# Kernel tuning notes

Hardware: AMD Instinct MI355X
Metric: run time of the kernel (lower is better)

Reference implementation:

```python
import math
import jax, jax.numpy as jnp
from jax import lax

D_MODEL = 1024
BATCH = 8
SEQ = 8192
DEPTH = 4
DEC_BATCH = 8
DEC_SEQ = 64
PAST_LEN = 1024

CHUNK = 64
N_META = 16
N_HEADS = 8
HEAD_DIM = 64
HD2 = 2 * HEAD_DIM
ATTN_WIDTH = N_HEADS * HD2
N_BUCKETS = 32
MAX_DISTANCE = 128
POOL_WINDOWS = (2, 4, 8, 16)
N_POOL_GROUPS = len(POOL_WINDOWS)
POOL_GROUP = D_MODEL // N_POOL_GROUPS
POOL_STATE = max(POOL_WINDOWS) - 1
D_FF = 4 * D_MODEL
N_ATTN_LAYERS = (DEPTH + 1) // 2
N_POOL_LAYERS = DEPTH // 2
Q_BLOCK = 128
EPS = 1e-6
SUBLN_EPS = 1e-5
NEG_INF = -1e30


def rms_norm(x, g, eps=EPS):
    xf = x.astype(jnp.float32)
    y = xf * lax.rsqrt(jnp.mean(xf * xf, axis=-1, keepdims=True) + eps)
    return (y * g.astype(jnp.float32)).astype(x.dtype)


def t5_bucket(rel):
    nb = N_BUCKETS // 2
    max_exact = nb // 2
    ret = jnp.where(rel > 0, nb, 0)
    n = jnp.abs(rel)
    nf = jnp.maximum(n, 1).astype(jnp.float32)
    large = max_exact + (jnp.log(nf / max_exact) / math.log(MAX_DISTANCE / max_exact)
                         * (nb - max_exact)).astype(jnp.int32)
    large = jnp.minimum(large, nb - 1)
    return ret + jnp.where(n < max_exact, n, large)


def rel_bias(q_pos, k_pos, table):
    bucket = t5_bucket(k_pos[None, :] - q_pos[:, None])
    return jnp.transpose(table[bucket].astype(jnp.float32), (2, 0, 1))


def diff_lambda(lq1, lk1, lq2, lk2, lam_init):
    f32 = lambda a: a.astype(jnp.float32)
    return (jnp.exp(jnp.sum(f32(lq1) * f32(lk1))) - jnp.exp(jnp.sum(f32(lq2) * f32(lk2)))
            + lam_init)


def qkv_proj(h, w_qkv):
    B, L, _ = h.shape
    qkv = jnp.einsum('bld,de->ble', h, w_qkv).reshape(B, L, 3, N_HEADS, HD2)
    return qkv[:, :, 0], qkv[:, :, 1], qkv[:, :, 2]


def diff_attend(q, k, v, bias, mask, lam, subln_g, lam_init):
    scale = HEAD_DIM ** -0.5
    s1 = jnp.einsum('bqhd,bkhd->bhqk', q[..., :HEAD_DIM], k[..., :HEAD_DIM]).astype(jnp.float32) * scale + bias
    s2 = jnp.einsum('bqhd,bkhd->bhqk', q[..., HEAD_DIM:], k[..., HEAD_DIM:]).astype(jnp.float32) * scale + bias
    s1 = jnp.where(mask, s1, NEG_INF)
    s2 = jnp.where(mask, s2, NEG_INF)
    p = jax.nn.softmax(s1, axis=-1) - lam * jax.nn.softmax(s2, axis=-1)
    o = jnp.einsum('bhqk,bkhd->bqhd', p.astype(v.dtype), v)
    o = rms_norm(o, subln_g, SUBLN_EPS) * (1.0 - lam_init)
    B, Lq = q.shape[:2]
    return o.reshape(B, Lq, ATTN_WIDTH)


def attend_rows(q, k_new, v_new, prev_k, prev_v, prev_pos, pos0, lam, subln_g, lam_init, rel_table):
    B, L = q.shape[:2]
    P = prev_k.shape[1]
    k_all = jnp.concatenate([jnp.broadcast_to(prev_k, (B,) + prev_k.shape[1:]), k_new], axis=1)
    v_all = jnp.concatenate([jnp.broadcast_to(prev_v, (B,) + prev_v.shape[1:]), v_new], axis=1)
    k_pos = jnp.concatenate([prev_pos.astype(jnp.int32), pos0 + jnp.arange(L, dtype=jnp.int32)])
    k_chunk = jnp.concatenate([jnp.full((P,), -1, jnp.int32), jnp.arange(L, dtype=jnp.int32) // CHUNK])

    def block(q_blk, start):
        idx = start + jnp.arange(q_blk.shape[1], dtype=jnp.int32)
        mask = k_chunk[None, :] <= (idx // CHUNK)[:, None]
        bias = rel_bias(pos0 + idx, k_pos, rel_table)
        return diff_attend(q_blk, k_all, v_all, bias, mask, lam, subln_g, lam_init)

    if L > Q_BLOCK:
        nblk = L // Q_BLOCK
        qb = q.reshape(B, nblk, Q_BLOCK, N_HEADS, HD2).swapaxes(0, 1)
        o = lax.map(lambda a: block(a[0], a[1] * Q_BLOCK), (qb, jnp.arange(nblk, dtype=jnp.int32)))
        return o.swapaxes(0, 1).reshape(B, L, ATTN_WIDTH)
    return block(q, 0)


def pool_mix(ext, n_prev, w_pool, scale):
    B, T, _ = ext.shape
    h = ext[:, n_prev:]
    L = T - n_prev
    c = jnp.cumsum(ext.astype(jnp.float32), axis=1)
    cnt = jnp.arange(1, T + 1, dtype=jnp.float32)[None, :, None]
    means = []
    for g, w in enumerate(POOL_WINDOWS):
        cg = c[..., g * POOL_GROUP:(g + 1) * POOL_GROUP]
        lower = jnp.pad(cg, ((0, 0), (w, 0), (0, 0)))[:, :T]
        means.append((cg - lower) / jnp.minimum(cnt, w))
    pooled = jnp.concatenate(means, axis=-1)[:, n_prev:]
    d = (pooled - h.astype(jnp.float32)).astype(ext.dtype).reshape(B, L, N_POOL_GROUPS, POOL_GROUP)
    y = jnp.einsum('blgc,gce->blge', d, w_pool).reshape(B, L, D_MODEL)
    return y * scale


def sq_relu_mlp(h, w_up, w_down):
    u = jnp.einsum('bld,df->blf', h, w_up)
    return jnp.einsum('blf,fd->bld', jnp.square(jax.nn.relu(u)), w_down)


def trunk(x, prev_k, prev_v, prev_pos, pos0, pool_prev, state_only_last,
          rel_table, norm_mix_pre, norm_mix_post, norm_ffn_pre, norm_ffn_post,
          w_qkv, lambda_q1, lambda_k1, lambda_q2, lambda_k2, subln_g, w_o,
          w_pool, pool_scale, w_up, w_down):
    ks, vs, tails = [], [], []
    for i in range(DEPTH):
        h = rms_norm(x, norm_mix_pre[i])
        last_state_only = state_only_last and i == DEPTH - 1
        if i % 2 == 0:
            a = i // 2
            q, k, v = qkv_proj(h, w_qkv[a])
            ks.append(k)
            vs.append(v)
            if last_state_only:
                break
            lam_init = 0.8 - 0.6 * math.exp(-0.3 * i)
            lam = diff_lambda(lambda_q1[a], lambda_k1[a], lambda_q2[a], lambda_k2[a], lam_init)
            o = attend_rows(q, k, v, prev_k[a], prev_v[a], prev_pos, pos0, lam, subln_g[a], lam_init, rel_table)
            y = jnp.einsum('ble,ed->bld', o, w_o[a])
        else:
            p = i // 2
            prev = pool_prev[p]
            ext = jnp.concatenate([jnp.broadcast_to(prev, (h.shape[0],) + prev.shape[1:]), h], axis=1)
            tails.append(ext[:, -POOL_STATE:])
            if last_state_only:
                break
            y = pool_mix(ext, prev.shape[1], w_pool[p], pool_scale[p])
        x = x + rms_norm(y, norm_mix_post[i])
        x = x + rms_norm(sq_relu_mlp(rms_norm(x, norm_ffn_pre[i]), w_up[i], w_down[i]), norm_ffn_post[i])
    return x, ks, vs, tails


def setup_inputs(seed: int = 0) -> dict:
    key = jax.random.key(seed)
    ks = jax.random.split(key, 24)
    n = lambda k, s, sc: jax.random.normal(k, s, jnp.float32) * sc
    return {
        "x_prompt": n(ks[0], (BATCH, SEQ, D_MODEL), 1.0),
        "x_sample": n(ks[1], (DEC_BATCH, DEC_SEQ, D_MODEL), 1.0),
        "cache_k": n(ks[2], (N_ATTN_LAYERS, DEC_BATCH, PAST_LEN, N_HEADS, HD2), 1.0),
        "cache_v": n(ks[3], (N_ATTN_LAYERS, DEC_BATCH, PAST_LEN, N_HEADS, HD2), 1.0),
        "state_pool": n(ks[4], (N_POOL_LAYERS, DEC_BATCH, POOL_STATE, D_MODEL), 1.0),
        "meta_tokens": n(ks[5], (N_META, D_MODEL), 1.0),
        "rel_bias_table": n(ks[6], (N_BUCKETS, N_HEADS), 0.5),
        "norm_mix_pre": 1.0 + n(ks[7], (DEPTH, D_MODEL), 0.05),
        "norm_mix_post": 1.0 + n(ks[8], (DEPTH, D_MODEL), 0.05),
        "norm_ffn_pre": 1.0 + n(ks[9], (DEPTH, D_MODEL), 0.05),
        "norm_ffn_post": 1.0 + n(ks[10], (DEPTH, D_MODEL), 0.05),
        "w_qkv": n(ks[11], (N_ATTN_LAYERS, D_MODEL, 3 * ATTN_WIDTH), D_MODEL ** -0.5),
        "lambda_q1": n(ks[12], (N_ATTN_LAYERS, HEAD_DIM), 0.1),
        "lambda_k1": n(ks[13], (N_ATTN_LAYERS, HEAD_DIM), 0.1),
        "lambda_q2": n(ks[14], (N_ATTN_LAYERS, HEAD_DIM), 0.1),
        "lambda_k2": n(ks[15], (N_ATTN_LAYERS, HEAD_DIM), 0.1),
        "subln_g": 1.0 + n(ks[16], (N_ATTN_LAYERS, HD2), 0.05),
        "w_o": n(ks[17], (N_ATTN_LAYERS, ATTN_WIDTH, D_MODEL), ATTN_WIDTH ** -0.5),
        "w_pool": n(ks[18], (N_POOL_LAYERS, N_POOL_GROUPS, POOL_GROUP, POOL_GROUP), POOL_GROUP ** -0.5),
        "pool_scale": 1.0 + n(ks[19], (N_POOL_LAYERS, D_MODEL), 0.1),
        "w_up": n(ks[20], (DEPTH, D_MODEL, D_FF), D_MODEL ** -0.5),
        "w_down": n(ks[21], (DEPTH, D_FF, D_MODEL), D_FF ** -0.5),
    }


def reference(x_prompt, x_sample, cache_k, cache_v, state_pool, meta_tokens, rel_bias_table,
              norm_mix_pre, norm_mix_post, norm_ffn_pre, norm_ffn_post, w_qkv,
              lambda_q1, lambda_k1, lambda_q2, lambda_k2, subln_g, w_o, w_pool, pool_scale,
              w_up, w_down):
    weights = (rel_bias_table, norm_mix_pre, norm_mix_post, norm_ffn_pre, norm_ffn_post,
               w_qkv, lambda_q1, lambda_k1, lambda_q2, lambda_k2, subln_g, w_o,
               w_pool, pool_scale, w_up, w_down)
    mdt = meta_tokens.dtype

    empty_kv = [jnp.zeros((1, 0, N_HEADS, HD2), mdt) for _ in range(N_ATTN_LAYERS)]
    empty_pool = [jnp.zeros((1, 0, D_MODEL), mdt) for _ in range(N_POOL_LAYERS)]
    _, meta_k, meta_v, meta_tail = trunk(meta_tokens[None], empty_kv, empty_kv,
                                         jnp.zeros((0,), jnp.int32), 0, empty_pool, True, *weights)

    y_prompt, k_p, v_p, tail_p = trunk(x_prompt, meta_k, meta_v, jnp.arange(N_META, dtype=jnp.int32),
                                       N_META, meta_tail, False, *weights)

    past = cache_k.shape[2]
    bd = x_sample.shape[0]
    prev_k_s = [jnp.concatenate([jnp.broadcast_to(meta_k[a], (bd,) + meta_k[a].shape[1:]), cache_k[a]], axis=1)
                for a in range(N_ATTN_LAYERS)]
    prev_v_s = [jnp.concatenate([jnp.broadcast_to(meta_v[a], (bd,) + meta_v[a].shape[1:]), cache_v[a]], axis=1)
                for a in range(N_ATTN_LAYERS)]
    prev_pos_s = jnp.concatenate([jnp.arange(N_META, dtype=jnp.int32) - N_META,
                                  jnp.arange(past, dtype=jnp.int32)])
    y_sample, k_s, v_s, tail_s = trunk(x_sample, prev_k_s, prev_v_s, prev_pos_s, past,
                                       [state_pool[p] for p in range(N_POOL_LAYERS)], False, *weights)

    bp = x_prompt.shape[0]
    k_prompt = jnp.stack([jnp.concatenate([jnp.broadcast_to(meta_k[a], (bp,) + meta_k[a].shape[1:]), k_p[a]], axis=1)
                          for a in range(N_ATTN_LAYERS)])
    v_prompt = jnp.stack([jnp.concatenate([jnp.broadcast_to(meta_v[a], (bp,) + meta_v[a].shape[1:]), v_p[a]], axis=1)
                          for a in range(N_ATTN_LAYERS)])
    pool_prompt = jnp.stack(tail_p)
    k_sample = jnp.stack(k_s)
    v_sample = jnp.stack(v_s)
    pool_sample = jnp.stack(tail_s)
    return (y_prompt, y_sample, k_prompt, v_prompt, pool_prompt, k_sample, v_sample, pool_sample)
```

## Files before the change

kernel.hip:

```cpp
#include <hip/hip_runtime.h>
#include <hip/hip_cooperative_groups.h>
#include <hip/hip_bf16.h>
#include <cstdio>
#include <cstdint>
namespace cg = cooperative_groups;
namespace pg8 {
#define PG8_LAS __attribute__((address_space(3)))
typedef unsigned short bf16_t;
typedef short bf16x8 __attribute__((ext_vector_type(8)));
typedef float f32x4 __attribute__((ext_vector_type(4)));
typedef unsigned u32x4 __attribute__((ext_vector_type(4)));
constexpr int BM = 256, BK = 64, HALF = 128, HTB = HALF * BK * 2  , STAGE_BYTES = 8 * HTB, NXCD = 8, WGM = 8;

__host__ __device__ __forceinline__ int lds_byte(int r, int c) { const int st = (r >> 4) * 2 + (c >> 5), rr = r & 15, cc = c & 31, ob = rr * 64 + cc * 2; return st * 1024 + (ob ^ (((ob >> 9) & 1) << 5)); }
__host__ __device__ __forceinline__ void stage_rc(int b, int& R, int& C) { const int st = b / 1024, sb = b % 1024, swz = sb ^ (((sb >> 9) & 1) << 5); R = (st >> 1) * 16 + swz / 64; C = (st & 1) * 32 + (swz % 64) / 2; }
__host__ __device__ __forceinline__ int perm32(int rho) { const int n = rho >> 4, i = rho & 15; return 8 * (i >> 2) + 4 * n + (i & 3); }

struct Unit { int pm, pn; };
struct Gemm { const bf16_t* A; const bf16_t* Bt; int M, N, K, lda, ldb, acs; };

struct StaticOrder {
    int nM, nN, nwg, G, c;
    __host__ __device__ void init(int M, int N, int G_, int c_) { nM = M / BM; nN = N / BM; nwg = nM * nN; G = G_; c = c_; }
    __host__ __device__ bool next(int i, Unit& u) const {
// ... 201 lines not shown
#define ONE_LAUNCH 1
#endif

__device__ __forceinline__ unsigned f2bf(float f) { unsigned u = __builtin_bit_cast(unsigned, f); return (u + 0x7fffu + ((u >> 16) & 1u)) >> 16; }
__device__ __forceinline__ unsigned pk2(float lo, float hi) { return f2bf(lo) | (f2bf(hi) << 16); }
__device__ __forceinline__ float bflo(unsigned w) { return __builtin_bit_cast(float, w << 16); }
__device__ __forceinline__ float bfhi(unsigned w) { return __builtin_bit_cast(float, w & 0xffff0000u); }
__device__ __forceinline__ float wave_sum(float v) {
#pragma unroll
    for (int o = 1; o < 64; o <<= 1) v += __shfl_xor(v, o);
    return v;
}

struct Args { const float* in[22]; float* out; unsigned char* ws; int lo, hi; };
typedef const __attribute__((address_space(4))) Args& ArgsRef;
__device__ __forceinline__ int mk_tid(int wv) { int t; asm volatile("v_mbcnt_lo_u32_b32 %0, -1, 0\n\tv_mbcnt_hi_u32_b32 %0, -1, %0" : "=v"(t)); return wv * 64 + t; }
struct Frame {
    LAS unsigned char* lds; int tid, lane, wave, vcu, G;
    float* out; unsigned char* ws;
};

__device__ __forceinline__ void transpose_item(const float* W, int K, int N, bf16* WT, LAS float* scr, int item, int lane, const float* nscale) {
    const int nblk = N / 32, kb = item / nblk, nb = item % nblk, k0 = 64 * kb, n0 = 32 * nb;
#pragma unroll 8
    for (int i = 0; i < 32; ++i) { const int kk = 2 * i + (lane >> 5); scr[kk * 33 + (lane & 31)] = W[(size_t)(k0 + kk) * N + n0 + (lane & 31)]; }
    asm volatile("s_waitcnt lgkmcnt(0)" ::: "memory");
    const int c = lane & 7;
#pragma unroll
    for (int j = 0; j < 4; ++j) { const int n = (lane >> 3) + 8 * j; const LAS float* s = scr + (8 * c) * 33 + n; const float sc = nscale ? nscale[n0 + n] : 1.f;
        u32x4 o; o.x = pk2(s[0 * 33] * sc, s[1 * 33] * sc); o.y = pk2(s[2 * 33] * sc, s[3 * 33] * sc); o.z = pk2(s[4 * 33] * sc, s[5 * 33] * sc); o.w = pk2(s[6 * 33] * sc, s[7 * 33] * sc);
        *(u32x4*)(WT + (size_t)(n0 + n) * K + k0 + 8 * c) = o; }
    asm volatile("s_waitcnt lgkmcnt(0)" ::: "memory");
}
__device__ __forceinline__ const float* xin_row(ArgsRef A, int row) {
    return row < ROW_S ? A.in[0] + (size_t)row * D : row < ROW_M ? A.in[1] + (size_t)(row - ROW_S) * D : A.in[5] + (size_t)(row - ROW_M) * D;
}
__device__ __forceinline__ float* xres_row(const Frame& F, int row) {
    return row < ROW_S ? F.out + OFF_YP + (size_t)row * D : row < ROW_M ? F.out + OFF_YS + (size_t)(row - ROW_S) * D : (float*)(F.ws + WS_XM) + (size_t)(row - ROW_M) * D;
}
__device__ __forceinline__ void prologue(ArgsRef A, Frame& F) {
    { const int t_ = mk_tid(F.wave); F.tid = t_; F.lane = t_ & 63; }
    LAS float* scr = (LAS float*)(F.lds + F.wave * 16384);
    const int gw = F.vcu * 8 + F.wave, NGW = F.G * 8;
    constexpr int I_QKV = 16 * 96, I_O = 16 * 32, I_UP = 16 * 128, I_DN = 64 * 32, I_PL = 4 * 8;
    constexpr int NITEMS = 2 * I_QKV + 2 * I_O + 4 * I_UP + 4 * I_DN + 8 * I_PL;
    for (int it = gw; it < NITEMS; it += NGW) {
        int r = it;
        if (r < 2 * I_QKV) { const int a = r / I_QKV; transpose_item(A.in[11] + (size_t)a * D * 3072, D, 3072, (bf16*)(F.ws + WS_WQKV) + (size_t)a * 3072 * D, scr, r % I_QKV, F.lane, nullptr); continue; } r -= 2 * I_QKV;
        if (r < 2 * I_O) { const int a = r / I_O; transpose_item(A.in[17] + (size_t)a * D * D, D, D, (bf16*)(F.ws + WS_WO) + (size_t)a * D * D, scr, r % I_O, F.lane, nullptr); continue; } r -= 2 * I_O;
        if (r < 4 * I_UP) { const int i = r / I_UP; transpose_item(A.in[20] + (size_t)i * D * FF, D, FF, (bf16*)(F.ws + WS_WUP) + (size_t)i * D * FF, scr, r % I_UP, F.lane, nullptr); continue; } r -= 4 * I_UP;
        if (r < 4 * I_DN) { const int i = r / I_DN; transpose_item(A.in[21] + (size_t)i * D * FF, FF, D, (bf16*)(F.ws + WS_WDN) + (size_t)i * D * FF, scr, r % I_DN, F.lane, nullptr); continue; } r -= 4 * I_DN;
        { const int pg = r / I_PL; transpose_item(A.in[18] + (size_t)pg * 65536, 256, 256, (bf16*)(F.ws + WS_WPOOL) + (size_t)pg * 65536, scr, r % I_PL, F.lane, A.in[19] + pg * 256); }
    }
    for (int it = gw; it < 32768; it += NGW) {
        const int j = it & 1023, b = (it >> 10) & 7, kv = (it >> 13) & 1, a = it >> 14;
        const float* src = (kv ? A.in[3] : A.in[2]) + ((size_t)(a * 8 + b) * 1024 + j) * D;
        bf16* dst = (bf16*)(F.ws + (kv ? WS_VXS : WS_KXS)) + (size_t)a * KXS_LAYER + (size_t)(b * EXT_S + 16 + j) * D;
#pragma unroll
        for (int q = 0; q < 4; ++q) { const f32x4 v = *(const f32x4*)(src + 4 * F.lane + 256 * q); u32x2 w; w.x = pk2(v.x, v.y); w.y = pk2(v.z, v.w); *(u32x2*)(dst + 4 * F.lane + 256 * q) = w; }
    }
    const float* g = A.in[7];
    for (int row = gw; row < MPAD; row += NGW) {
        bf16* xn = (bf16*)(F.ws + WS_XN) + (size_t)row * D;
        if (row >= ROWS_VALID) {
#pragma unroll
            for (int q = 0; q < 4; ++q) *(u32x2*)(xn + 4 * F.lane + 256 * q) = (u32x2){0u, 0u};
            continue; }
        const float* x = xin_row(A, row); f32x4 v[4]; float ss = 0.f;
#pragma unroll
        for (int q = 0; q < 4; ++q) { v[q] = *(const f32x4*)(x + 4 * F.lane + 256 * q); ss += v[q].x * v[q].x + v[q].y * v[q].y + v[q].z * v[q].z + v[q].w * v[q].w; }
        const float r = 1.0f / sqrtf(wave_sum(ss) * (1.f / D) + EPS);
#pragma unroll
        for (int q = 0; q < 4; ++q) { const f32x4 gg = *(const f32x4*)(g + 4 * F.lane + 256 * q); u32x2 w; w.x = pk2(v[q].x * r * gg.x, v[q].y * r * gg.y); w.y = pk2(v[q].z * r * gg.z, v[q].w * r * gg.w);
            *(u32x2*)(xn + 4 * F.lane + 256 * q) = w; }
    }
}
__device__ __forceinline__ void fin_phase(ArgsRef A, Frame& F, bool from_inputs, const float* gpost, const float* gnext) {
    { const int t_ = mk_tid(F.wave); F.tid = t_; F.lane = t_ & 63; }
    const int gw = F.vcu * 8 + F.wave, NGW = F.G * 8;
    const bf16* YB = (const bf16*)(F.ws + WS_YB);
    for (int row = gw; row < ROWS_VALID; row += NGW) {
        const bf16* y = YB + (size_t)row * D; const float* xi = from_inputs ? xin_row(A, row) : xres_row(F, row); float* xo = xres_row(F, row);
        f32x4 yv[4], xv[4]; float ss = 0.f;
#pragma unroll
        for (int q = 0; q < 4; ++q) { const u32x2 w = *(const u32x2*)(y + 4 * F.lane + 256 * q); yv[q] = (f32x4){bflo(w.x), bfhi(w.x), bflo(w.y), bfhi(w.y)};
            xv[q] = *(const f32x4*)(xi + 4 * F.lane + 256 * q); ss += yv[q].x * yv[q].x + yv[q].y * yv[q].y + yv[q].z * yv[q].z + yv[q].w * yv[q].w; }
        const float r = 1.0f / sqrtf(wave_sum(ss) * (1.f / D) + EPS); float s2 = 0.f;
#pragma unroll
        for (int q = 0; q < 4; ++q) { const f32x4 gg = *(const f32x4*)(gpost + 4 * F.lane + 256 * q); xv[q] = xv[q] + yv[q] * r * gg; *(f32x4*)(xo + 4 * F.lane + 256 * q) = xv[q];
            s2 += xv[q].x * xv[q].x + xv[q].y * xv[q].y + xv[q].z * xv[q].z + xv[q].w * xv[q].w; }
        if (gnext) { const float r2 = 1.0f / sqrtf(wave_sum(s2) * (1.f / D) + EPS); bf16* xn = (bf16*)(F.ws + WS_XN) + (size_t)row * D;
#pragma unroll
            for (int q = 0; q < 4; ++q) { const f32x4 gg = *(const f32x4*)(gnext + 4 * F.lane + 256 * q); u32x2 w; w.x = pk2(xv[q].x * r2 * gg.x, xv[q].y * r2 * gg.y); w.y = pk2(xv[q].z * r2 * gg.z, xv[q].w * r2 * gg.w);
                *(u32x2*)(xn + 4 * F.lane + 256 * q) = w; } }
    }
}
__device__ __forceinline__ f32x2 pool_h(ArgsRef A, const Frame& F, int grp, int b, int t, int col, int p) {
    const bf16* XN = (const bf16*)(F.ws + WS_XN);
    if (t >= 0) { const int row = grp == 0 ? b * 8192 + t : grp == 1 ? ROW_S + b * 64 + t : ROW_M + t; const unsigned w = *(const unsigned*)(XN + (size_t)row * D + col); return (f32x2){bflo(w), bfhi(w)}; }
    if (grp == 0) { const unsigned w = *(const unsigned*)(XN + (size_t)(ROW_M + 16 + t) * D + col); return (f32x2){bflo(w), bfhi(w)}; }
    if (grp == 1) return *(const f32x2*)(A.in[4] + ((size_t)(p * 8 + b) * 15 + 15 + t) * D + col);
    return (f32x2){0.f, 0.f};
}
__device__ __forceinline__ void pool_phase(ArgsRef A, Frame& F, int p) {
    { const int t_ = mk_tid(F.wave); F.tid = t_; F.lane = t_ & 63; }
    bf16* DB = (bf16*)(F.ws + WS_QB);
    const int col = 2 * F.tid, w = 2 << (col >> 8);
    for (int it = F.vcu; it < 2065; it += F.G) {
        int grp, b, t0, nr;
        if (it < 2048) { grp = 0; b = it >> 8; t0 = (it & 255) * 32; nr = 32; } else if (it < 2064) { const int s = it - 2048; grp = 1; b = s >> 1; t0 = (s & 1) * 32; nr = 32; } else { grp = 2; b = 0; t0 = 0; nr = 16; }
        f32x2 sum = {0.f, 0.f};
        for (int j = 1; j < w; ++j) sum += pool_h(A, F, grp, b, t0 - j, col, p);
        for (int t = t0; t < t0 + nr; ++t) {
            const f32x2 cur = pool_h(A, F, grp, b, t, col, p); sum += cur;
            const float inv = 1.0f / (float)(grp == 2 ? min(t + 1, w) : w);
            const int row = grp == 0 ? b * 8192 + t : grp == 1 ? ROW_S + b * 64 + t : ROW_M + t;
            *(unsigned*)(DB + (size_t)row * D + col) = pk2(sum.x * inv - cur.x, sum.y * inv - cur.y);
            sum -= pool_h(A, F, grp, b, t - w + 1, col, p);
            if (grp == 0 && t >= 8177) *(f32x2*)(F.out + OFF_PP + ((size_t)(p * 8 + b) * 15 + (t - 8177)) * D + col) = cur;
            if (grp == 1 && t >= 49) *(f32x2*)(F.out + OFF_PS + ((size_t)(p * 8 + b) * 15 + (t - 49)) * D + col) = cur;
        }
    }
}

namespace att {
constexpr int KSTR = 272;
constexpr int TB = 16384;
constexpr int OFF_K0 = 0, OFF_K1 = TB, OFF_V0 = 2 * TB, OFF_V1 = 3 * TB, OFF_BT = 4 * TB, OFF_GT = OFF_BT + 2048, OFF_Q = 5 * TB, XB = 16384;
static_assert(OFF_BT >= 4 * XB && OFF_GT + 512 <= OFF_Q && OFF_Q + 2 * TB <= 131072, "attention LDS map");
constexpr float THR = 48.0f;
constexpr float NEG = -1e30f;
struct AUnit { const bf16* K; const bf16* V; const bf16* KM; const bf16* VM; const bf16* Q; bf16* O; int P, L, x, h; };
__device__ __forceinline__ float max3f(float a, float b, float c) { float r; asm("v_max3_f32 %0, %1, %2, %3" : "=v"(r) : "v"(a), "v"(b), "v"(c)); return r; }
__device__ __forceinline__ float swapmax(float v) { auto rr = __builtin_amdgcn_permlane32_swap(__float_as_uint(v), __float_as_uint(v), false, false); return fmaxf(__uint_as_float(rr[0]), __uint_as_float(rr[1])); }
__device__ __forceinline__ float swapsum(float v) { auto rr = __builtin_amdgcn_permlane32_swap(__float_as_uint(v), __float_as_uint(v), false, false); return __uint_as_float(rr[0]) + __uint_as_float(rr[1]); }
typedef __bf16 bf16x2_t __attribute__((ext_vector_type(2)));
__device__ __forceinline__ unsigned cvtpk(float lo, float hi) { f32x2 v = {lo, hi}; bf16x2_t b = __builtin_convertvector(v, bf16x2_t); return __builtin_bit_cast(unsigned, b); }
__device__ __forceinline__ s16x4 vtr(const LAS unsigned char* p) { return __builtin_bit_cast(s16x4, __builtin_amdgcn_ds_read_tr16_b64_v4i16((LAS s16x4*)p)); }
__device__ __forceinline__ void glds16(const void* gsrc, unsigned lds_dst) { unsigned keep;
    asm volatile("s_mov_b32 %0, m0\n\ts_mov_b32 m0, %2\n\ts_nop 0\n\tglobal_load_lds_dwordx4 %1, off\n\ts_mov_b32 m0, %0" : "=&s"(keep) : "v"(gsrc), "s"(lds_dst) : "memory"); }
__device__ __forceinline__ bf16x8 pack8(const f32x16& S, int o) {
    u32x4 w; w.x = cvtpk(S[o], S[o + 1]); w.y = cvtpk(S[o + 2], S[o + 3]); w.z = cvtpk(S[o + 4], S[o + 5]); w.w = cvtpk(S[o + 6], S[o + 7]); return __builtin_bit_cast(bf16x8, w);
}

__device__ __forceinline__ void attn_unit(const int wv, LAS unsigned char* lds, const AUnit& u, const float* lq1, const float* lk1, const float* lq2, const float* lk2, const int layer_a, const float* relb, const float* subg) {
    const int tid = mk_tid(wv), lane = tid & 63, wid = wv, mp = wid >> 2, rg = wid & 3, q32 = lane & 31, hi = lane >> 5;
    LAS float* BT = (LAS float*)(lds + OFF_BT); LAS float* GT = (LAS float*)(lds + OFF_GT);
    {
        const float b15 = relb[15 * 8 + u.h];
        if (tid < 448) { const int rel = tid - 192, n = rel < 0 ? -rel : rel;
            int bk = n < 8 ? n : n < 12 ? 8 : n < 16 ? 9 : n < 23 ? 10 : n < 32 ? 11 : n < 46 ? 12 : n < 64 ? 13 : n < 91 ? 14 : 15; if (rel > 0) bk += 16;
            BT[tid] = (relb[bk * 8 + u.h] - b15) * LOG2E; }
        if (tid >= 384) GT[tid - 384] = subg[tid - 384] * (layer_a == 0 ? 0.8f : 0.52928698f);
    }
    const int vrows = min(128, u.L - 128 * u.x);
    const bool active = rg * 32 < vrows;
    const int ch = rg >> 1;
    const int NTw = active ? (u.P + min((2 * u.x + ch + 1) * 64, u.L) + 48) >> 6 : 0;
    const int NT = (u.P + min((2 * u.x + 2) * 64, u.L) + 48) >> 6;
    const int eq0 = u.P + 128 * u.x + rg * 32, eq = eq0 + q32;
    unsigned goff[2];
#pragma unroll
    for (int j = 0; j < 2; ++j) { const int row = wid * 8 + 4 * j + (lane >> 4), x = ((row & 3) << 2) | ((row >> 2) & 3), c = (lane & 15) ^ x; goff[j] = (unsigned)(row * 1024 + u.h * 128 + c * 8); }
    const unsigned ldst = (unsigned)wid * 2048u; const unsigned lds0 = (unsigned)(size_t)lds;
#define ATT_DMA(base, bufoff) do { _Pragma("unroll") for (int j_ = 0; j_ < 2; ++j_) \
        glds16((base) + goff[j_], (unsigned)__builtin_amdgcn_readfirstlane((int)(lds0 + (unsigned)(bufoff) + ldst + j_ * 1024))); } while (0)
#define ATT_ISSUE_K(t, bufoff) do { const bf16* b_ = ((t) == 0 && wid < 2) ? u.KM : u.K + (size_t)(t) * 65536; ATT_DMA(b_, bufoff); } while (0)
#define ATT_ISSUE_V(t, bufoff) do { const bf16* b_ = ((t) == 0 && wid < 2) ? u.VM : u.V + (size_t)(t) * 65536; ATT_DMA(b_, bufoff); } while (0)
#define ATT_WAITBAR() do { asm volatile("s_waitcnt vmcnt(0) lgkmcnt(0)" ::: "memory"); __builtin_amdgcn_s_barrier(); asm volatile("" ::: "memory"); } while (0)
    int koff[4];
    { const int x = ((q32 & 3) << 2) | ((q32 >> 2) & 3);
#pragma unroll
      for (int d0 = 0; d0 < 4; ++d0) koff[d0] = q32 * 256 + (((mp * 8 + 2 * d0 + hi) ^ x) << 4); }
    int vofs[4][2];
    { const int qq = (lane & 15) >> 2, cl = 2 * ((lane >> 4) & 1) + ((lane & 3) >> 1), sub = 8 * (lane & 1);
#pragma unroll
      for (int dvb = 0; dvb < 4; ++dvb)
#pragma unroll
          for (int hf = 0; hf < 2; ++hf) vofs[dvb][hf] = (8 * hf + 4 * hi + qq) * 256 + ((((dvb ^ qq) << 2) | (cl ^ (2 * hf + hi))) << 4) + sub; }
    {
        const bf16* qb_ = u.Q + (size_t)(128 * u.x + wid * 16) * 1024;
#pragma unroll
        for (int j = 0; j < 4; ++j) { const int row = 4 * j + (lane >> 4), x = ((row & 3) << 2) | ((row >> 2) & 3), c = (lane & 15) ^ x;
            glds16(qb_ + row * 1024 + u.h * 128 + c * 8, (unsigned)__builtin_amdgcn_readfirstlane((int)(lds0 + OFF_Q + wid * 4096 + j * 1024))); }
    }
    ATT_ISSUE_K(0, OFF_K0); ATT_ISSUE_V(0, OFF_V0); if (NT > 1) ATT_ISSUE_K(1, OFF_K1);
    ATT_WAITBAR();
    f32x16 O[4];
#pragma unroll
    for (int i = 0; i < 4; ++i)
#pragma unroll
        for (int r = 0; r < 16; ++r) O[i][r] = 0.f;
    float m = 0.f, l = 0.f;
    f32x16 SA0, SA1, SB0, SB1;
    const f32x16 zero16 = {0.f, 0.f, 0.f, 0.f, 0.f, 0.f, 0.f, 0.f, 0.f, 0.f, 0.f, 0.f, 0.f, 0.f, 0.f, 0.f};
#define ATT_SB() __builtin_amdgcn_sched_barrier(0)
#define ATT_QK(S0_, S1_, kbufoff) do { const LAS unsigned char* kb_ = lds + (kbufoff); const LAS unsigned char* qb2_ = lds + OFF_Q + rg * 8192; \
        bf16x8 kfa[4], kfb[4], qfr[4]; \
        _Pragma("unroll") for (int d0 = 0; d0 < 4; ++d0) { kfa[d0] = *(const LAS bf16x8*)(kb_ + koff[d0]); kfb[d0] = *(const LAS bf16x8*)(kb_ + koff[d0] + 8192); qfr[d0] = *(const LAS bf16x8*)(qb2_ + koff[d0]); } \
        ATT_SB(); \
        S0_ = __builtin_amdgcn_mfma_f32_32x32x16_bf16(kfa[0], qfr[0], zero16, 0, 0, 0); S1_ = __builtin_amdgcn_mfma_f32_32x32x16_bf16(kfb[0], qfr[0], zero16, 0, 0, 0); \
        _Pragma("unroll") for (int d0 = 1; d0 < 4; ++d0) { S0_ = __builtin_amdgcn_mfma_f32_32x32x16_bf16(kfa[d0], qfr[d0], S0_, 0, 0, 0); S1_ = __builtin_amdgcn_mfma_f32_32x32x16_bf16(kfb[d0], qfr[d0], S1_, 0, 0, 0); } } while (0)
#define ATT_VLD(bank, ks) do { _Pragma("unroll") for (int dvb = 0; dvb < 4; ++dvb) { bank[dvb][0] = vtr(vb_ + (ks) * 4096 + vofs[dvb][0]); bank[dvb][1] = vtr(vb_ + (ks) * 4096 + vofs[dvb][1]); } } while (0)
#define ATT_PV(bank, ks, C0, C1) do { const bf16x8 pb = pack8(((ks) < 2) ? C0 : C1, 8 * ((ks) & 1)); \
        _Pragma("unroll") for (int dvb = 0; dvb < 4; ++dvb) { const bf16x8 vf = (bf16x8){bank[dvb][0][0], bank[dvb][0][1], bank[dvb][0][2], bank[dvb][0][3], bank[dvb][1][0], bank[dvb][1][1], bank[dvb][1][2], bank[dvb][1][3]}; \
            O[dvb] = __builtin_amdgcn_mfma_f32_32x32x16_bf16(vf, pb, O[dvb], 0, 0, 0); } } while (0)
#define ATT_STEP(C0, C1, N0, N1, t_) do { const int t = (t_); const int cur = t & 1; \
        if (t + 2 < NT) ATT_ISSUE_K(t + 2, cur ? OFF_K1 : OFF_K0); \
        if (t + 1 < NT) ATT_ISSUE_V(t + 1, cur ? OFF_V0 : OFF_V1); \
        { \
            const int k0 = t * 64; \
            if (k0 + 154 > eq0) { const LAS float* bt_ = BT + (k0 - eq + 192 + 4 * hi); \
                _Pragma("unroll") for (int r = 0; r < 16; ++r) { C0[r] += bt_[(r & 3) + 8 * (r >> 2)]; } \
                ATT_SB(); \
                _Pragma("unroll") for (int r = 0; r < 16; ++r) { C1[r] += bt_[32 + (r & 3) + 8 * (r >> 2)]; } } \
            if (t >= NTw - 1) { const bool all_ = t >= NTw; _Pragma("unroll") for (int r = 0; r < 16; ++r) { if (r >= 8 || all_) C0[r] = NEG; C1[r] = NEG; } } \
            if (__any(m != 0.f)) { _Pragma("unroll") for (int r = 0; r < 16; ++r) { C0[r] -= m; C1[r] -= m; } } \
            float mx = max3f(C0[0], C1[0], C0[1]), mx2 = max3f(C1[1], C0[2], C1[2]); \
            _Pragma("unroll") for (int r = 3; r < 15; r += 2) { mx = max3f(mx, C0[r], C1[r]); mx2 = max3f(mx2, C0[r + 1], C1[r + 1]); } \
            mx = max3f(mx, mx2, C0[15]); mx = fmaxf(mx, C1[15]); \
            mx = swapmax(mx); \
            if (__any(mx > THR || (t == 0 && mx < -THR))) { const float dl = (t == 0) ? mx : fmaxf(mx, 0.f); m += dl; const float f = (t == 0) ? 1.f : __builtin_amdgcn_exp2f(-dl); l *= f; \
                _Pragma("unroll") for (int r = 0; r < 16; ++r) { C0[r] -= dl; C1[r] -= dl; } \
                _Pragma("unroll") for (int i = 0; i < 4; ++i) _Pragma("unroll") for (int r = 0; r < 16; ++r) O[i][r] *= f; } \
        } \
        ATT_SB(); \
        if (t + 1 < NT) ATT_QK(N0, N1, cur ? OFF_K0 : OFF_K1); \
        ATT_SB(); \
        { \
            const LAS unsigned char* vb_ = lds + (cur ? OFF_V1 : OFF_V0); \
            s16x4 vA[4][2], vB[4][2]; \
            ATT_VLD(vA, 0); \
            ATT_SB(); \
            float ls = 0.f; \
            _Pragma("unroll") for (int r = 0; r < 16; ++r) { C0[r] = __builtin_amdgcn_exp2f(C0[r]); C1[r] = __builtin_amdgcn_exp2f(C1[r]); ls += C0[r] + C1[r]; } \
            l += ls; \
            ATT_SB(); \
            ATT_VLD(vB, 1); ATT_SB(); ATT_PV(vA, 0, C0, C1); ATT_SB(); \
            ATT_VLD(vA, 2); ATT_SB(); ATT_PV(vB, 1, C0, C1); ATT_SB(); \
            ATT_VLD(vB, 3); ATT_SB(); ATT_PV(vA, 2, C0, C1); ATT_SB(); \
            ATT_PV(vB, 3, C0, C1); \
        } \
        ATT_WAITBAR(); } while (0)
    ATT_QK(SA0, SA1, OFF_K0);
    ATT_WAITBAR();
    for (int tt = 0; tt < NT; tt += 2) { ATT_STEP(SA0, SA1, SB0, SB1, tt); if (tt + 1 < NT) ATT_STEP(SB0, SB1, SA0, SA1, tt + 1); }
#undef ATT_STEP
#undef ATT_QK
#undef ATT_VLD
#undef ATT_PV
#undef ATT_SB
#undef ATT_WAITBAR
#undef ATT_ISSUE_K
#undef ATT_ISSUE_V
#undef ATT_DMA
    const int tid2_ = mk_tid(wv);
    const int lane2 = tid2_ & 63, q32b = lane2 & 31, hib = lane2 >> 5;
    float lam;
    { float s1 = lq1[lane2] * lk1[lane2], s2 = lq2[lane2] * lk2[lane2]; s1 = wave_sum(s1); s2 = wave_sum(s2); lam = expf(s1) - expf(s2) + (layer_a == 0 ? 0.2f : 0.47071302f); }
    l = swapsum(l); const float inv = active ? 1.0f / l : 0.f;
    LAS float* xb = (LAS float*)(lds + rg * XB);
    if (mp == 1) { const float f = inv * lam;
#pragma unroll
        for (int i = 0; i < 4; ++i)
#pragma unroll
            for (int r = 0; r < 16; ++r) xb[(i * 16 + r) * 64 + lane2] = O[i][r] * f; }
    __syncthreads();
    if (mp == 0 && active) {
        float ss = 0.f;
#pragma unroll
        for (int i = 0; i < 4; ++i)
#pragma unroll
            for (int r = 0; r < 16; ++r) { const float o = O[i][r] * inv - xb[(i * 16 + r) * 64 + lane2]; O[i][r] = o; ss += o * o; }
        ss = swapsum(ss); const float rs = 1.0f / sqrtf(ss * (1.f / 128.f) + SUBLN_EPS);
        asm volatile("s_waitcnt lgkmcnt(0)" ::: "memory");
        LAS unsigned char* stg = (LAS unsigned char*)xb;
#pragma unroll
        for (int i = 0; i < 4; ++i)
#pragma unroll
            for (int r4 = 0; r4 < 4; ++r4) { const int dv0 = 32 * i + 8 * r4 + 4 * hib; const f32x4 gg = *(const LAS f32x4*)(GT + dv0);
                u32x2 w; w.x = cvtpk(O[i][4 * r4] * rs * gg.x, O[i][4 * r4 + 1] * rs * gg.y); w.y = cvtpk(O[i][4 * r4 + 2] * rs * gg.z, O[i][4 * r4 + 3] * rs * gg.w);
                *(LAS u32x2*)(stg + q32b * KSTR + dv0 * 2) = w; }
        asm volatile("s_waitcnt lgkmcnt(0)" ::: "memory");
        bf16* og = u.O + (size_t)(128 * u.x + rg * 32) * 1024 + u.h * 128;
#pragma unroll
        for (int i = 0; i < 8; ++i) { const int row = i * 4 + (lane2 >> 4), c16 = lane2 & 15; const u32x4 v = *(const LAS u32x4*)(stg + row * KSTR + c16 * 16);
            if (rg * 32 + row < vrows) *(u32x4*)(og + (size_t)row * 1024 + c16 * 8) = v; }
    }
    __syncthreads();
}
__device__ __forceinline__ void attn_phase(ArgsRef A, Frame& F, int a) {
    const bf16* QB = (const bf16*)(F.ws + WS_QB); bf16* OB = (bf16*)(F.ws + WS_XN); const bf16* KX = (const bf16*)(F.ws + WS_KX); const bf16* VX = (const bf16*)(F.ws + WS_VX);
    const bf16* KXS = (const bf16*)(F.ws + WS_KXS) + (size_t)a * KXS_LAYER; const bf16* VXS = (const bf16*)(F.ws + WS_VXS) + (size_t)a * KXS_LAYER;
    { const int gt = blockIdx.x * 512 + mk_tid(F.wave);
      for (int i = gt; i < 65536; i += F.G * 512) { const int c4 = i & 255, r = (i >> 8) & 15, b = (i >> 12) & 7, kv = i >> 15;
          const f32x4 v = *(const f32x4*)((const float*)(F.ws + (kv ? WS_MFV : WS_MFK)) + r * 1024 + c4 * 4);
          *(f32x4*)(F.out + (kv ? OFF_VP : OFF_KP) + (size_t)a * 8 * EXT_P * 1024 + (size_t)(b * EXT_P + r) * 1024 + c4 * 4) = v; } }
    for (int n = F.vcu; n < 4168; n += F.G) {
        AUnit u; u.KM = (const bf16*)(F.ws + WS_KXM); u.VM = (const bf16*)(F.ws + WS_VXM);
// ... 166 lines not shown
```

Measured before the change: 11.93 ms.

## Batch row loads in prologue/fin phases, register-cache pooling window, constant LDS offsets

The KV-cache conversion, input RMSNorm and fin_phase loops now process four rows per wave per iteration. All loads are issued first, and the wave reductions are interleaved with shuffles to raise memory-level parallelism. The pooling mixer preloads its 47-row window into registers instead of re-reading each input row up to twice. In the attention loop, LDS addresses are precomputed as absolute unsigned offsets and buffer parity becomes a compile-time constant, to cut address arithmetic. These changes raise register pressure and add clamped redundant loads for tail rows.

```diff
diff --git a/kernel.hip b/kernel.hip
--- a/kernel.hip
+++ b/kernel.hip
@@ -277,47 +277,82 @@
         if (r < 4 * I_DN) { const int i = r / I_DN; transpose_item(A.in[21] + (size_t)i * D * FF, FF, D, (bf16*)(F.ws + WS_WDN) + (size_t)i * D * FF, scr, r % I_DN, F.lane, nullptr); continue; } r -= 4 * I_DN;
         { const int pg = r / I_PL; transpose_item(A.in[18] + (size_t)pg * 65536, 256, 256, (bf16*)(F.ws + WS_WPOOL) + (size_t)pg * 65536, scr, r % I_PL, F.lane, A.in[19] + pg * 256); }
     }
-    for (int it = gw; it < 32768; it += NGW) {
-        const int j = it & 1023, b = (it >> 10) & 7, kv = (it >> 13) & 1, a = it >> 14;
-        const float* src = (kv ? A.in[3] : A.in[2]) + ((size_t)(a * 8 + b) * 1024 + j) * D;
-        bf16* dst = (bf16*)(F.ws + (kv ? WS_VXS : WS_KXS)) + (size_t)a * KXS_LAYER + (size_t)(b * EXT_S + 16 + j) * D;
-#pragma unroll
-        for (int q = 0; q < 4; ++q) { const f32x4 v = *(const f32x4*)(src + 4 * F.lane + 256 * q); u32x2 w; w.x = pk2(v.x, v.y); w.y = pk2(v.z, v.w); *(u32x2*)(dst + 4 * F.lane + 256 * q) = w; }
+    for (int it0 = gw; it0 < 32768; it0 += 4 * NGW) {
+        f32x4 v[4][4];
+#pragma unroll
+        for (int r4 = 0; r4 < 4; ++r4) { const int it = min(it0 + r4 * NGW, 32767); const int j = it & 1023, b = (it >> 10) & 7, kv = (it >> 13) & 1, a = it >> 14;
+            const float* src = (kv ? A.in[3] : A.in[2]) + ((size_t)(a * 8 + b) * 1024 + j) * D;
+#pragma unroll
+            for (int q = 0; q < 4; ++q) v[r4][q] = *(const f32x4*)(src + 4 * F.lane + 256 * q); }
+#pragma unroll
+        for (int r4 = 0; r4 < 4; ++r4) { const int it = it0 + r4 * NGW; if (it < 32768) { const int j = it & 1023, b = (it >> 10) & 7, kv = (it >> 13) & 1, a = it >> 14;
+            bf16* dst = (bf16*)(F.ws + (kv ? WS_VXS : WS_KXS)) + (size_t)a * KXS_LAYER + (size_t)(b * EXT_S + 16 + j) * D;
+#pragma unroll
+            for (int q = 0; q < 4; ++q) { u32x2 w; w.x = pk2(v[r4][q].x, v[r4][q].y); w.y = pk2(v[r4][q].z, v[r4][q].w); *(u32x2*)(dst + 4 * F.lane + 256 * q) = w; } } }
     }
     const float* g = A.in[7];
-    for (int row = gw; row < MPAD; row += NGW) {
-        bf16* xn = (bf16*)(F.ws + WS_XN) + (size_t)row * D;
-        if (row >= ROWS_VALID) {
-#pragma unroll
-            for (int q = 0; q < 4; ++q) *(u32x2*)(xn + 4 * F.lane + 256 * q) = (u32x2){0u, 0u};
-            continue; }
-        const float* x = xin_row(A, row); f32x4 v[4]; float ss = 0.f;
-#pragma unroll
-        for (int q = 0; q < 4; ++q) { v[q] = *(const f32x4*)(x + 4 * F.lane + 256 * q); ss += v[q].x * v[q].x + v[q].y * v[q].y + v[q].z * v[q].z + v[q].w * v[q].w; }
-        const float r = 1.0f / sqrtf(wave_sum(ss) * (1.f / D) + EPS);
-#pragma unroll
-        for (int q = 0; q < 4; ++q) { const f32x4 gg = *(const f32x4*)(g + 4 * F.lane + 256 * q); u32x2 w; w.x = pk2(v[q].x * r * gg.x, v[q].y * r * gg.y); w.y = pk2(v[q].z * r * gg.z, v[q].w * r * gg.w);
-            *(u32x2*)(xn + 4 * F.lane + 256 * q) = w; }
+    for (int row = ROWS_VALID + gw; row < MPAD; row += NGW) { bf16* xn = (bf16*)(F.ws + WS_XN) + (size_t)row * D;
+#pragma unroll
+        for (int q = 0; q < 4; ++q) *(u32x2*)(xn + 4 * F.lane + 256 * q) = (u32x2){0u, 0u}; }
+    for (int row0 = gw; row0 < ROWS_VALID; row0 += 4 * NGW) {
+        f32x4 v[4][4]; float ss[4];
+#pragma unroll
+        for (int j = 0; j < 4; ++j) { const float* x = xin_row(A, min(row0 + j * NGW, ROWS_VALID - 1)); ss[j] = 0.f;
+#pragma unroll
+            for (int q = 0; q < 4; ++q) v[j][q] = *(const f32x4*)(x + 4 * F.lane + 256 * q); }
+#pragma unroll
+        for (int j = 0; j < 4; ++j) {
+#pragma unroll
+            for (int q = 0; q < 4; ++q) ss[j] += v[j][q].x * v[j][q].x + v[j][q].y * v[j][q].y + v[j][q].z * v[j][q].z + v[j][q].w * v[j][q].w; }
+#pragma unroll
+        for (int o = 1; o < 64; o <<= 1) {
+#pragma unroll
+            for (int j = 0; j < 4; ++j) ss[j] += __shfl_xor(ss[j], o); }
+#pragma unroll
+        for (int j = 0; j < 4; ++j) { const int row = row0 + j * NGW; const float r = 1.0f / sqrtf(ss[j] * (1.f / D) + EPS); bf16* xn = (bf16*)(F.ws + WS_XN) + (size_t)row * D;
+#pragma unroll
+            for (int q = 0; q < 4; ++q) { const f32x4 gg = *(const f32x4*)(g + 4 * F.lane + 256 * q); u32x2 w; w.x = pk2(v[j][q].x * r * gg.x, v[j][q].y * r * gg.y); w.y = pk2(v[j][q].z * r * gg.z, v[j][q].w * r * gg.w);
+                if (row < ROWS_VALID) *(u32x2*)(xn + 4 * F.lane + 256 * q) = w; } }
     }
 }
 __device__ __forceinline__ void fin_phase(ArgsRef A, Frame& F, bool from_inputs, const float* gpost, const float* gnext) {
     { const int t_ = mk_tid(F.wave); F.tid = t_; F.lane = t_ & 63; }
+    constexpr int FR = 4;
     const int gw = F.vcu * 8 + F.wave, NGW = F.G * 8;
     const bf16* YB = (const bf16*)(F.ws + WS_YB);
-    for (int row = gw; row < ROWS_VALID; row += NGW) {
-        const bf16* y = YB + (size_t)row * D; const float* xi = from_inputs ? xin_row(A, row) : xres_row(F, row); float* xo = xres_row(F, row);
-        f32x4 yv[4], xv[4]; float ss = 0.f;
-#pragma unroll
-        for (int q = 0; q < 4; ++q) { const u32x2 w = *(const u32x2*)(y + 4 * F.lane + 256 * q); yv[q] = (f32x4){bflo(w.x), bfhi(w.x), bflo(w.y), bfhi(w.y)};
-            xv[q] = *(const f32x4*)(xi + 4 * F.lane + 256 * q); ss += yv[q].x * yv[q].x + yv[q].y * yv[q].y + yv[q].z * yv[q].z + yv[q].w * yv[q].w; }
-        const float r = 1.0f / sqrtf(wave_sum(ss) * (1.f / D) + EPS); float s2 = 0.f;
-#pragma unroll
-        for (int q = 0; q < 4; ++q) { const f32x4 gg = *(const f32x4*)(gpost + 4 * F.lane + 256 * q); xv[q] = xv[q] + yv[q] * r * gg; *(f32x4*)(xo + 4 * F.lane + 256 * q) = xv[q];
-            s2 += xv[q].x * xv[q].x + xv[q].y * xv[q].y + xv[q].z * xv[q].z + xv[q].w * xv[q].w; }
-        if (gnext) { const float r2 = 1.0f / sqrtf(wave_sum(s2) * (1.f / D) + EPS); bf16* xn = (bf16*)(F.ws + WS_XN) + (size_t)row * D;
-#pragma unroll
-            for (int q = 0; q < 4; ++q) { const f32x4 gg = *(const f32x4*)(gnext + 4 * F.lane + 256 * q); u32x2 w; w.x = pk2(xv[q].x * r2 * gg.x, xv[q].y * r2 * gg.y); w.y = pk2(xv[q].z * r2 * gg.z, xv[q].w * r2 * gg.w);
-                *(u32x2*)(xn + 4 * F.lane + 256 * q) = w; } }
+    const int lo4 = 4 * F.lane;
+    for (int row0 = gw; row0 < ROWS_VALID; row0 += NGW * FR) {
+        f32x4 yv[FR][4], xv[FR][4]; float ss[FR];
+#pragma unroll
+        for (int j = 0; j < FR; ++j) { const int row = min(row0 + j * NGW, ROWS_VALID - 1); const bf16* y = YB + (size_t)row * D; const float* xi = from_inputs ? xin_row(A, row) : xres_row(F, row); ss[j] = 0.f;
+#pragma unroll
+            for (int q = 0; q < 4; ++q) { const u32x2 w = *(const u32x2*)(y + lo4 + 256 * q); yv[j][q] = (f32x4){bflo(w.x), bfhi(w.x), bflo(w.y), bfhi(w.y)}; xv[j][q] = *(const f32x4*)(xi + lo4 + 256 * q); } }
+#pragma unroll
+        for (int j = 0; j < FR; ++j) {
+#pragma unroll
+            for (int q = 0; q < 4; ++q) ss[j] += yv[j][q].x * yv[j][q].x + yv[j][q].y * yv[j][q].y + yv[j][q].z * yv[j][q].z + yv[j][q].w * yv[j][q].w; }
+#pragma unroll
+        for (int o = 1; o < 64; o <<= 1) {
+#pragma unroll
+            for (int j = 0; j < FR; ++j) ss[j] += __shfl_xor(ss[j], o); }
+        float s2[FR];
+#pragma unroll
+        for (int j = 0; j < FR; ++j) { const int row = row0 + j * NGW; const float r = 1.0f / sqrtf(ss[j] * (1.f / D) + EPS); s2[j] = 0.f;
+#pragma unroll
+            for (int q = 0; q < 4; ++q) { const f32x4 gg = *(const f32x4*)(gpost + lo4 + 256 * q); xv[j][q] = xv[j][q] + yv[j][q] * r * gg;
+                if (row < ROWS_VALID) *(f32x4*)(xres_row(F, row) + lo4 + 256 * q) = xv[j][q];
+                s2[j] += xv[j][q].x * xv[j][q].x + xv[j][q].y * xv[j][q].y + xv[j][q].z * xv[j][q].z + xv[j][q].w * xv[j][q].w; } }
+        if (gnext) {
+#pragma unroll
+            for (int o = 1; o < 64; o <<= 1) {
+#pragma unroll
+                for (int j = 0; j < FR; ++j) s2[j] += __shfl_xor(s2[j], o); }
+#pragma unroll
+            for (int j = 0; j < FR; ++j) { const int row = row0 + j * NGW; const float r2 = 1.0f / sqrtf(s2[j] * (1.f / D) + EPS); bf16* xn = (bf16*)(F.ws + WS_XN) + (size_t)row * D;
+#pragma unroll
+                for (int q = 0; q < 4; ++q) { const f32x4 gg = *(const f32x4*)(gnext + lo4 + 256 * q); u32x2 w; w.x = pk2(xv[j][q].x * r2 * gg.x, xv[j][q].y * r2 * gg.y); w.y = pk2(xv[j][q].z * r2 * gg.z, xv[j][q].w * r2 * gg.w);
+                    if (row < ROWS_VALID) *(u32x2*)(xn + lo4 + 256 * q) = w; } }
+        }
     }
 }
 __device__ __forceinline__ f32x2 pool_h(ArgsRef A, const Frame& F, int grp, int b, int t, int col, int p) {
@@ -334,16 +369,24 @@
     for (int it = F.vcu; it < 2065; it += F.G) {
         int grp, b, t0, nr;
         if (it < 2048) { grp = 0; b = it >> 8; t0 = (it & 255) * 32; nr = 32; } else if (it < 2064) { const int s = it - 2048; grp = 1; b = s >> 1; t0 = (s & 1) * 32; nr = 32; } else { grp = 2; b = 0; t0 = 0; nr = 16; }
+        f32x2 h[47];
+#pragma unroll
+        for (int i = 0; i < 47; ++i) h[i] = (i - 15 < nr) ? pool_h(A, F, grp, b, t0 - 15 + i, col, p) : (f32x2){0.f, 0.f};
         f32x2 sum = {0.f, 0.f};
-        for (int j = 1; j < w; ++j) sum += pool_h(A, F, grp, b, t0 - j, col, p);
-        for (int t = t0; t < t0 + nr; ++t) {
-            const f32x2 cur = pool_h(A, F, grp, b, t, col, p); sum += cur;
-            const float inv = 1.0f / (float)(grp == 2 ? min(t + 1, w) : w);
-            const int row = grp == 0 ? b * 8192 + t : grp == 1 ? ROW_S + b * 64 + t : ROW_M + t;
-            *(unsigned*)(DB + (size_t)row * D + col) = pk2(sum.x * inv - cur.x, sum.y * inv - cur.y);
-            sum -= pool_h(A, F, grp, b, t - w + 1, col, p);
-            if (grp == 0 && t >= 8177) *(f32x2*)(F.out + OFF_PP + ((size_t)(p * 8 + b) * 15 + (t - 8177)) * D + col) = cur;
-            if (grp == 1 && t >= 49) *(f32x2*)(F.out + OFF_PS + ((size_t)(p * 8 + b) * 15 + (t - 49)) * D + col) = cur;
+#pragma unroll
+        for (int j = 1; j < 16; ++j) if (j < w) sum += h[15 - j];
+#pragma unroll
+        for (int i = 0; i < 32; ++i) { const int t = t0 + i;
+            if (i < nr) {
+                const f32x2 cur = h[15 + i]; sum += cur;
+                const float inv = 1.0f / (float)(grp == 2 ? min(t + 1, w) : w);
+                const int row = grp == 0 ? b * 8192 + t : grp == 1 ? ROW_S + b * 64 + t : ROW_M + t;
+                *(unsigned*)(DB + (size_t)row * D + col) = pk2(sum.x * inv - cur.x, sum.y * inv - cur.y);
+                const f32x2 old = (w == 2) ? h[15 + i - 1] : (w == 4) ? h[15 + i - 3] : (w == 8) ? h[15 + i - 7] : h[15 + i - 15];
+                sum -= old;
+                if (grp == 0 && t >= 8177) *(f32x2*)(F.out + OFF_PP + ((size_t)(p * 8 + b) * 15 + (t - 8177)) * D + col) = cur;
+                if (grp == 1 && t >= 49) *(f32x2*)(F.out + OFF_PS + ((size_t)(p * 8 + b) * 15 + (t - 49)) * D + col) = cur;
+            }
         }
     }
 }
@@ -384,25 +427,26 @@
     const int NTw = active ? (u.P + min((2 * u.x + ch + 1) * 64, u.L) + 48) >> 6 : 0;
     const int NT = (u.P + min((2 * u.x + 2) * 64, u.L) + 48) >> 6;
     const int eq0 = u.P + 128 * u.x + rg * 32, eq = eq0 + q32;
+    const unsigned lds0 = (unsigned)(size_t)lds;
     unsigned goff[2];
 #pragma unroll
     for (int j = 0; j < 2; ++j) { const int row = wid * 8 + 4 * j + (lane >> 4), x = ((row & 3) << 2) | ((row >> 2) & 3), c = (lane & 15) ^ x; goff[j] = (unsigned)(row * 1024 + u.h * 128 + c * 8); }
-    const unsigned ldst = (unsigned)wid * 2048u; const unsigned lds0 = (unsigned)(size_t)lds;
+    const unsigned ldst = (unsigned)wid * 2048u;
 #define ATT_DMA(base, bufoff) do { _Pragma("unroll") for (int j_ = 0; j_ < 2; ++j_) \
         glds16((base) + goff[j_], (unsigned)__builtin_amdgcn_readfirstlane((int)(lds0 + (unsigned)(bufoff) + ldst + j_ * 1024))); } while (0)
 #define ATT_ISSUE_K(t, bufoff) do { const bf16* b_ = ((t) == 0 && wid < 2) ? u.KM : u.K + (size_t)(t) * 65536; ATT_DMA(b_, bufoff); } while (0)
 #define ATT_ISSUE_V(t, bufoff) do { const bf16* b_ = ((t) == 0 && wid < 2) ? u.VM : u.V + (size_t)(t) * 65536; ATT_DMA(b_, bufoff); } while (0)
 #define ATT_WAITBAR() do { asm volatile("s_waitcnt vmcnt(0) lgkmcnt(0)" ::: "memory"); __builtin_amdgcn_s_barrier(); asm volatile("" ::: "memory"); } while (0)
-    int koff[4];
+    unsigned koff[4];
     { const int x = ((q32 & 3) << 2) | ((q32 >> 2) & 3);
 #pragma unroll
-      for (int d0 = 0; d0 < 4; ++d0) koff[d0] = q32 * 256 + (((mp * 8 + 2 * d0 + hi) ^ x) << 4); }
-    int vofs[4][2];
+      for (int d0 = 0; d0 < 4; ++d0) koff[d0] = lds0 + (unsigned)(q32 * 256 + (((mp * 8 + 2 * d0 + hi) ^ x) << 4)); }
+    unsigned vofs[4][2];
     { const int qq = (lane & 15) >> 2, cl = 2 * ((lane >> 4) & 1) + ((lane & 3) >> 1), sub = 8 * (lane & 1);
 #pragma unroll
       for (int dvb = 0; dvb < 4; ++dvb)
 #pragma unroll
-          for (int hf = 0; hf < 2; ++hf) vofs[dvb][hf] = (8 * hf + 4 * hi + qq) * 256 + ((((dvb ^ qq) << 2) | (cl ^ (2 * hf + hi))) << 4) + sub; }
+          for (int hf = 0; hf < 2; ++hf) vofs[dvb][hf] = lds0 + (unsigned)((8 * hf + 4 * hi + qq) * 256 + ((((dvb ^ qq) << 2) | (cl ^ (2 * hf + hi))) << 4) + sub); }
     {
         const bf16* qb_ = u.Q + (size_t)(128 * u.x + wid * 16) * 1024;
 #pragma unroll
@@ -420,17 +464,17 @@
     f32x16 SA0, SA1, SB0, SB1;
     const f32x16 zero16 = {0.f, 0.f, 0.f, 0.f, 0.f, 0.f, 0.f, 0.f, 0.f, 0.f, 0.f, 0.f, 0.f, 0.f, 0.f, 0.f};
 #define ATT_SB() __builtin_amdgcn_sched_barrier(0)
-#define ATT_QK(S0_, S1_, kbufoff) do { const LAS unsigned char* kb_ = lds + (kbufoff); const LAS unsigned char* qb2_ = lds + OFF_Q + rg * 8192; \
+#define ATT_QK(S0_, S1_, kbufoff) do { unsigned qsh_ = (unsigned)(OFF_Q + rg * 8192); asm volatile("" : "+s"(qsh_));     \
         bf16x8 kfa[4], kfb[4], qfr[4]; \
-        _Pragma("unroll") for (int d0 = 0; d0 < 4; ++d0) { kfa[d0] = *(const LAS bf16x8*)(kb_ + koff[d0]); kfb[d0] = *(const LAS bf16x8*)(kb_ + koff[d0] + 8192); qfr[d0] = *(const LAS bf16x8*)(qb2_ + koff[d0]); } \
+        _Pragma("unroll") for (int d0 = 0; d0 < 4; ++d0) { kfa[d0] = *(const LAS bf16x8*)(size_t)(koff[d0] + (unsigned)(kbufoff)); kfb[d0] = *(const LAS bf16x8*)(size_t)(koff[d0] + (unsigned)(kbufoff) + 8192u); qfr[d0] = *(const LAS bf16x8*)(size_t)(koff[d0] + qsh_); } \
         ATT_SB(); \
         S0_ = __builtin_amdgcn_mfma_f32_32x32x16_bf16(kfa[0], qfr[0], zero16, 0, 0, 0); S1_ = __builtin_amdgcn_mfma_f32_32x32x16_bf16(kfb[0], qfr[0], zero16, 0, 0, 0); \
         _Pragma("unroll") for (int d0 = 1; d0 < 4; ++d0) { S0_ = __builtin_amdgcn_mfma_f32_32x32x16_bf16(kfa[d0], qfr[d0], S0_, 0, 0, 0); S1_ = __builtin_amdgcn_mfma_f32_32x32x16_bf16(kfb[d0], qfr[d0], S1_, 0, 0, 0); } } while (0)
-#define ATT_VLD(bank, ks) do { _Pragma("unroll") for (int dvb = 0; dvb < 4; ++dvb) { bank[dvb][0] = vtr(vb_ + (ks) * 4096 + vofs[dvb][0]); bank[dvb][1] = vtr(vb_ + (ks) * 4096 + vofs[dvb][1]); } } while (0)
+#define ATT_VLD(bank, ks) do { _Pragma("unroll") for (int dvb = 0; dvb < 4; ++dvb) { bank[dvb][0] = vtr((const LAS unsigned char*)(size_t)(vofs[dvb][0] + vb_ + (unsigned)((ks) * 4096))); bank[dvb][1] = vtr((const LAS unsigned char*)(size_t)(vofs[dvb][1] + vb_ + (unsigned)((ks) * 4096))); } } while (0)
 #define ATT_PV(bank, ks, C0, C1) do { const bf16x8 pb = pack8(((ks) < 2) ? C0 : C1, 8 * ((ks) & 1)); \
         _Pragma("unroll") for (int dvb = 0; dvb < 4; ++dvb) { const bf16x8 vf = (bf16x8){bank[dvb][0][0], bank[dvb][0][1], bank[dvb][0][2], bank[dvb][0][3], bank[dvb][1][0], bank[dvb][1][1], bank[dvb][1][2], bank[dvb][1][3]}; \
             O[dvb] = __builtin_amdgcn_mfma_f32_32x32x16_bf16(vf, pb, O[dvb], 0, 0, 0); } } while (0)
-#define ATT_STEP(C0, C1, N0, N1, t_) do { const int t = (t_); const int cur = t & 1; \
+#define ATT_STEP(C0, C1, N0, N1, t_, PAR) do { const int t = (t_); constexpr int cur = (PAR); \
         if (t + 2 < NT) ATT_ISSUE_K(t + 2, cur ? OFF_K1 : OFF_K0); \
         if (t + 1 < NT) ATT_ISSUE_V(t + 1, cur ? OFF_V0 : OFF_V1); \
         { \
@@ -453,7 +497,7 @@
         if (t + 1 < NT) ATT_QK(N0, N1, cur ? OFF_K0 : OFF_K1); \
         ATT_SB(); \
         { \
-            const LAS unsigned char* vb_ = lds + (cur ? OFF_V1 : OFF_V0); \
+            constexpr unsigned vb_ = (unsigned)(cur ? OFF_V1 : OFF_V0); \
             s16x4 vA[4][2], vB[4][2]; \
             ATT_VLD(vA, 0); \
             ATT_SB(); \
@@ -469,7 +513,7 @@
         ATT_WAITBAR(); } while (0)
     ATT_QK(SA0, SA1, OFF_K0);
     ATT_WAITBAR();
-    for (int tt = 0; tt < NT; tt += 2) { ATT_STEP(SA0, SA1, SB0, SB1, tt); if (tt + 1 < NT) ATT_STEP(SB0, SB1, SA0, SA1, tt + 1); }
+    for (int tt = 0; tt < NT; tt += 2) { ATT_STEP(SA0, SA1, SB0, SB1, tt, 0); if (tt + 1 < NT) ATT_STEP(SB0, SB1, SA0, SA1, tt + 1, 1); }
 #undef ATT_STEP
 #undef ATT_QK
 #undef ATT_VLD
```

Measured after the change: 11.51 ms. -3.5%, faster.
